# Kernel tuning notes

Measured on AMD Instinct MI355X. Metric: run time of the kernel, lower is better.

## Reference

```python
"""Hybrid bidirectional encoder trunk (DEPTH layers) applied to two request batches with shared weights.

Each layer: pre-RMSNorm -> ONE combined input projection whose columns are partitioned into
[q | k | v | ssm-input | attention-gate | ssm-gate]. Branch A is a bidirectional S5-style MIMO
complex-diagonal state-space layer (32 groups of 16 channels, 64-dim complex state per group,
ZOH discretisation, associative scan forward and backward, sum of the two directions, + D*u, then
GELU and a GLU that projects to D_MODEL). Branch B is bidirectional grouped-query attention (16 q /
4 kv heads, head_dim 64) with per-head RMS-normalised q/k and 2-D axial rotary positions over the
token grid (row = t // GRID_W, col = t % GRID_W), swept in 128-query blocks, then projected to
D_MODEL. Branches are merged by per-channel sigmoid gates computed from the normalised input, then
one output projection adds to the residual. Then pre-RMSNorm squared-ReLU MLP (4*D_MODEL).

Inputs:  x_prompt (BATCH, SEQ, D_MODEL), x_sample (DEC_BATCH, DEC_SEQ, D_MODEL), weights stacked
         with a leading DEPTH axis.
Outputs: (y_prompt (BATCH, SEQ, D_MODEL), y_sample (DEC_BATCH, DEC_SEQ, D_MODEL)).
"""
import math
import jax, jax.numpy as jnp
from jax import lax

D_MODEL = 1024
BATCH = 16
SEQ = 4096
DEPTH = 2
DEC_BATCH = 2
DEC_SEQ = 8192

GRID_W = 64
N_Q_HEADS = 16
N_KV_HEADS = 4
HEAD_DIM = 64
Q_BLOCK = 128
ROPE_THETA = 10000.0
AXIS_DIM = HEAD_DIM // 2
Q_WIDTH = N_Q_HEADS * HEAD_DIM
KV_WIDTH = N_KV_HEADS * HEAD_DIM
SSM_WIDTH = 512
SSM_GROUP = 16
N_SSM_GROUPS = SSM_WIDTH // SSM_GROUP
SSM_STATE = 64
N_DIRECTIONS = 2
STEP_MIN = 1e-3
STEP_MAX = 1e-1
D_FF = 4 * D_MODEL
EPS = 1e-6
IN_WIDTH = Q_WIDTH + 2 * KV_WIDTH + SSM_WIDTH + 2 * D_MODEL
SPLIT_POINTS = (
    Q_WIDTH,
    Q_WIDTH + KV_WIDTH,
    Q_WIDTH + 2 * KV_WIDTH,
    Q_WIDTH + 2 * KV_WIDTH + SSM_WIDTH,
    Q_WIDTH + 2 * KV_WIDTH + SSM_WIDTH + D_MODEL,
)


def rms_norm(x, gain):
    xf = x.astype(jnp.float32)
    xf = xf * lax.rsqrt(jnp.mean(xf * xf, axis=-1, keepdims=True) + EPS)
    return (xf * gain.astype(jnp.float32)).astype(x.dtype)


def axial_rope_tables(seq_len):
    """cos/sin of shape (L, HEAD_DIM//2): first AXIS_DIM//2 pairs use the row index,
    the remaining pairs use the column index."""
    rows = seq_len // GRID_W
    row_idx = jnp.broadcast_to(jnp.arange(rows)[:, None], (rows, GRID_W)).reshape(seq_len)
    col_idx = jnp.broadcast_to(jnp.arange(GRID_W)[None, :], (rows, GRID_W)).reshape(seq_len)
    inv_freq = ROPE_THETA ** (-jnp.arange(0, AXIS_DIM, 2, dtype=jnp.float32) / AXIS_DIM)
    ang_r = row_idx.astype(jnp.float32)[:, None] * inv_freq[None, :]
    ang_c = col_idx.astype(jnp.float32)[:, None] * inv_freq[None, :]
    ang = jnp.concatenate([ang_r, ang_c], axis=-1)
    return jnp.cos(ang), jnp.sin(ang)


def apply_axial_rope(x, cos, sin):
    xf = x.astype(jnp.float32).reshape(*x.shape[:-1], HEAD_DIM // 2, 2)
    x1, x2 = xf[..., 0], xf[..., 1]
    c = cos[:, None, :]
    s = sin[:, None, :]
    out = jnp.stack([x1 * c - x2 * s, x1 * s + x2 * c], axis=-1).reshape(x.shape)
    return out.astype(x.dtype)


def gqa_attention(q, k, v):
    """Bidirectional GQA swept over 128-query blocks.
    q (B, L, Hq, Dh), k/v (B, L, Hkv, Dh) -> (B, L, Hq*Dh)."""
    b, l = q.shape[0], q.shape[1]
    rep = N_Q_HEADS // N_KV_HEADS
    n_blocks = l // Q_BLOCK
    qb = q.reshape(b, n_blocks, Q_BLOCK, N_KV_HEADS, rep, HEAD_DIM).transpose(1, 0, 2, 3, 4, 5)
    scale = HEAD_DIM ** -0.5

    def block(q_blk):
        s = jnp.einsum("bqgrd,bkgd->bgrqk", q_blk, k,
                       preferred_element_type=jnp.float32) * scale
        p = jax.nn.softmax(s, axis=-1)
        return jnp.einsum("bgrqk,bkgd->bqgrd", p.astype(v.dtype), v)

    o = lax.map(block, qb)
    return o.transpose(1, 0, 2, 3, 4, 5).reshape(b, l, Q_WIDTH)


def _linear_recurrence(e1, e2):
    a1, x1 = e1
    a2, x2 = e2
    return a1 * a2, a2 * x1 + x2


def s5_bidirectional(u, lam_re, lam_im, log_step, b_re, b_im, c_re, c_im, d_skip):
    """u (B, L, SSM_WIDTH); direction-stacked params: lam (2, G, P), log_step (2, G),
    b (2, G, P, 16), c (2, G, 16, P); d_skip (SSM_WIDTH,). Returns (B, L, SSM_WIDTH)."""
    bsz, l, _ = u.shape
    uf = u.astype(jnp.float32).reshape(bsz, l, N_SSM_GROUPS, SSM_GROUP)
    lam = lax.complex(lam_re.astype(jnp.float32), lam_im.astype(jnp.float32))
    step = jnp.exp(log_step.astype(jnp.float32))
    lam_bar = jnp.exp(lam * step[..., None])
    b = lax.complex(b_re.astype(jnp.float32), b_im.astype(jnp.float32))
    b_bar = ((lam_bar - 1.0) / lam)[..., None] * b
    c = lax.complex(c_re.astype(jnp.float32), c_im.astype(jnp.float32))

    def one_sequence(useq):
        ucx = useq.astype(jnp.complex64)
        outs = []
        for direction, rev in ((0, False), (1, True)):
            bu = jnp.einsum("gpc,lgc->lgp", b_bar[direction], ucx)
            a = jnp.broadcast_to(lam_bar[direction], bu.shape)
            _, h = lax.associative_scan(_linear_recurrence, (a, bu), reverse=rev, axis=0)
            outs.append(jnp.einsum("gcp,lgp->lgc", c[direction], h).real)
        return outs[0] + outs[1]

    y = lax.map(one_sequence, uf)
    y = y + d_skip.astype(jnp.float32).reshape(N_SSM_GROUPS, SSM_GROUP) * uf
    return y.reshape(bsz, l, SSM_WIDTH).astype(u.dtype)


def encoder_layer(x, cos, sin, norm_mix, w_in, q_norm, k_norm, w_attn_proj,
                  lam_re, lam_im, log_step, b_re, b_im, c_re, c_im, d_skip,
                  w_glu_a, w_glu_b, w_out, norm_mlp, w_ff1, w_ff2):
    bsz, l, _ = x.shape
    xn = rms_norm(x, norm_mix)
    proj = xn @ w_in
    q, k, v, u, g_attn, g_ssm = jnp.split(proj, SPLIT_POINTS, axis=-1)

    q = rms_norm(q.reshape(bsz, l, N_Q_HEADS, HEAD_DIM), q_norm)
    k = rms_norm(k.reshape(bsz, l, N_KV_HEADS, HEAD_DIM), k_norm)
    q = apply_axial_rope(q, cos, sin)
    k = apply_axial_rope(k, cos, sin)
    v = v.reshape(bsz, l, N_KV_HEADS, HEAD_DIM)
    attn_out = gqa_attention(q, k, v) @ w_attn_proj

    y = jax.nn.gelu(s5_bidirectional(u, lam_re, lam_im, log_step, b_re, b_im, c_re, c_im, d_skip))
    ssm_out = (y @ w_glu_a) * jax.nn.sigmoid(y @ w_glu_b)

    merged = jax.nn.sigmoid(g_attn) * attn_out + jax.nn.sigmoid(g_ssm) * ssm_out
    x = x + merged @ w_out

    h = rms_norm(x, norm_mlp)
    x = x + jnp.square(jax.nn.relu(h @ w_ff1)) @ w_ff2
    return x


def setup_inputs(seed: int = 0) -> dict:
    key = jax.random.key(seed)
    ks = jax.random.split(key, 24)
    f32 = jnp.float32

    def normal(k, shape, scale):
        return jax.random.normal(k, shape, f32) * scale

    n_idx = jnp.arange(SSM_STATE, dtype=f32)
    lam_shape = (DEPTH, N_DIRECTIONS, N_SSM_GROUPS, SSM_STATE)
    return {
        "x_prompt": jax.random.normal(ks[0], (BATCH, SEQ, D_MODEL), f32),
        "x_sample": jax.random.normal(ks[1], (DEC_BATCH, DEC_SEQ, D_MODEL), f32),
        "norm_mix": 1.0 + normal(ks[2], (DEPTH, D_MODEL), 0.02),
        "w_in": normal(ks[3], (DEPTH, D_MODEL, IN_WIDTH), D_MODEL ** -0.5),
        "q_norm": 1.0 + normal(ks[4], (DEPTH, HEAD_DIM), 0.02),
        "k_norm": 1.0 + normal(ks[5], (DEPTH, HEAD_DIM), 0.02),
        "w_attn_proj": normal(ks[6], (DEPTH, Q_WIDTH, D_MODEL), Q_WIDTH ** -0.5),
        "ssm_lambda_re": -0.5 + normal(ks[7], lam_shape, 0.01),
        "ssm_lambda_im": math.pi * n_idx + normal(ks[8], lam_shape, 0.01),
        "ssm_log_step": jax.random.uniform(ks[9], (DEPTH, N_DIRECTIONS, N_SSM_GROUPS), f32,
                                           math.log(STEP_MIN), math.log(STEP_MAX)),
        "ssm_b_re": normal(ks[10], (DEPTH, N_DIRECTIONS, N_SSM_GROUPS, SSM_STATE, SSM_GROUP), SSM_GROUP ** -0.5),
        "ssm_b_im": normal(ks[11], (DEPTH, N_DIRECTIONS, N_SSM_GROUPS, SSM_STATE, SSM_GROUP), SSM_GROUP ** -0.5),
        "ssm_c_re": normal(ks[12], (DEPTH, N_DIRECTIONS, N_SSM_GROUPS, SSM_GROUP, SSM_STATE), SSM_STATE ** -0.5),
        "ssm_c_im": normal(ks[13], (DEPTH, N_DIRECTIONS, N_SSM_GROUPS, SSM_GROUP, SSM_STATE), SSM_STATE ** -0.5),
        "ssm_d": normal(ks[14], (DEPTH, SSM_WIDTH), 1.0),
        "w_glu_a": normal(ks[15], (DEPTH, SSM_WIDTH, D_MODEL), SSM_WIDTH ** -0.5),
        "w_glu_b": normal(ks[16], (DEPTH, SSM_WIDTH, D_MODEL), SSM_WIDTH ** -0.5),
        "w_out": normal(ks[17], (DEPTH, D_MODEL, D_MODEL), D_MODEL ** -0.5),
        "norm_mlp": 1.0 + normal(ks[18], (DEPTH, D_MODEL), 0.02),
        "w_ff1": normal(ks[19], (DEPTH, D_MODEL, D_FF), D_MODEL ** -0.5),
        "w_ff2": normal(ks[20], (DEPTH, D_FF, D_MODEL), D_FF ** -0.5),
    }


def reference(x_prompt, x_sample, norm_mix, w_in, q_norm, k_norm, w_attn_proj,
              ssm_lambda_re, ssm_lambda_im, ssm_log_step, ssm_b_re, ssm_b_im,
              ssm_c_re, ssm_c_im, ssm_d, w_glu_a, w_glu_b, w_out, norm_mlp, w_ff1, w_ff2):
    def trunk(x):
        cos, sin = axial_rope_tables(x.shape[1])
        for i in range(DEPTH):
            x = encoder_layer(
                x, cos, sin, norm_mix[i], w_in[i], q_norm[i], k_norm[i], w_attn_proj[i],
                ssm_lambda_re[i], ssm_lambda_im[i], ssm_log_step[i], ssm_b_re[i], ssm_b_im[i],
                ssm_c_re[i], ssm_c_im[i], ssm_d[i], w_glu_a[i], w_glu_b[i], w_out[i],
                norm_mlp[i], w_ff1[i], w_ff2[i])
        return x

    y_prompt = trunk(x_prompt)
    y_sample = trunk(x_sample)
    return (y_prompt, y_sample)
```

## Files before the change

### kernel.hip

```cpp
#include <hip/hip_runtime.h>
#include <hip/hip_cooperative_groups.h>
#include <cstdio>
namespace cg = cooperative_groups;

typedef unsigned short u16;
typedef __attribute__((ext_vector_type(8))) short bf16x8;
typedef __attribute__((ext_vector_type(4))) float f32x4;
typedef __attribute__((ext_vector_type(16))) float f32x16;
typedef __attribute__((ext_vector_type(4))) unsigned u32x4;
typedef __attribute__((ext_vector_type(2))) unsigned u32x2;
typedef __attribute__((ext_vector_type(2))) float f32x2;
typedef __attribute__((ext_vector_type(2))) __bf16 bf16v2;

#define DI __device__ __forceinline__
#ifndef PROBE_MASK
#define PROBE_MASK 0
#endif
#ifndef STAGGER_SLEEP
#define STAGGER_SLEEP 0
#endif
#ifndef N_LAUNCH_MODE
#define N_LAUNCH_MODE 1
#endif

constexpr int NT = 81920;
constexpr int NTP = 65536;
constexpr int NCH = 2560;
constexpr int ASTR = 768;
constexpr int NPHASE = 19;
constexpr int LDS_BYTES = 131072 + 1024;

constexpr size_t MiB = 1ull << 20;
constexpr size_t WS_WT_IN = 0;
constexpr size_t WS_WT_AP = 16 * MiB;
constexpr size_t WS_WT_GA = 20 * MiB;
constexpr size_t WS_WT_GB = 22 * MiB;
constexpr size_t WS_WT_OUT = 24 * MiB;
constexpr size_t WS_WT_FF1 = 28 * MiB;
constexpr size_t WS_WT_FF2 = 44 * MiB;
constexpr size_t WS_W1T = 60 * MiB;
constexpr size_t WS_WYT = 76 * MiB;
constexpr size_t WS_LPOW = 124 * MiB;
constexpr size_t WS_BBAR = 127 * MiB;
constexpr size_t WS_KTAB = 128 * MiB;
constexpr size_t WS_ROPE = 132 * MiB;
constexpr size_t WS_SSQ = 133 * MiB;
constexpr size_t WS_XN = 135 * MiB;
constexpr size_t WS_BIG = 295 * MiB;
constexpr size_t WS_Q = WS_BIG;
constexpr size_t WS_K = WS_BIG + 160 * MiB;
constexpr size_t WS_VT = WS_BIG + 200 * MiB;
constexpr size_t WS_ASSM = WS_BIG + 240 * MiB;
constexpr size_t WS_S = WS_BIG + 360 * MiB;
constexpr size_t WS_Y = WS_BIG + 440 * MiB;
constexpr size_t WS_ATTO = WS_BIG + 520 * MiB;
constexpr size_t WS_FF = WS_BIG;
constexpr size_t WS_END = WS_BIG + 680 * MiB;

struct P {
  const float* in[21];
  float* out;
  unsigned char* ws;
  int ph_lo, ph_hi;
};

DI u16 f2bf(float f) { unsigned u = __float_as_uint(f); u += 0x7fffu + ((u >> 16) & 1u); return (u16)(u >> 16); }
DI float bf2f(u16 h) { return __uint_as_float(((unsigned)h) << 16); }
DI unsigned pk2(float a, float b) {
  f32x2 v; v[0] = a; v[1] = b;
  bf16v2 r = __builtin_convertvector(v, bf16v2);
  return __builtin_bit_cast(unsigned, r);
}
DI float sigmoidf_(float x) { return 1.0f / (1.0f + __expf(-x)); }
DI float gelu_tanh(float x) {
  float z = 0.7978845608028654f * (x + 0.044715f * x * x * x);
  float e = __expf(2.0f * z);
  return 0.5f * x * (2.0f - 2.0f / (e + 1.0f));
}


DI void sincos_d(double x, double* sn, double* cs) {
  const double TWO_PI_HI = 6.283185307179586232e+00, TWO_PI_LO = 2.449293598294706414e-16;
  double k = rint(x * 0.15915494309189534561);
  double r = (x - k * TWO_PI_HI) - k * TWO_PI_LO;
  r *= 0.25;
  double r2 = r * r;
  double s = 1.0, c = 1.0;
  s = 1.0 - r2 / (18.0 * 19.0);
  s = 1.0 - r2 / (16.0 * 17.0) * s;
  s = 1.0 - r2 / (14.0 * 15.0) * s;
  s = 1.0 - r2 / (12.0 * 13.0) * s;
  s = 1.0 - r2 / (10.0 * 11.0) * s;
  s = 1.0 - r2 / (8.0 * 9.0) * s;
  s = 1.0 - r2 / (6.0 * 7.0) * s;
  s = 1.0 - r2 / (4.0 * 5.0) * s;
  s = 1.0 - r2 / (2.0 * 3.0) * s;
  s *= r;
  c = 1.0 - r2 / (17.0 * 18.0);
  c = 1.0 - r2 / (15.0 * 16.0) * c;
  c = 1.0 - r2 / (13.0 * 14.0) * c;
  c = 1.0 - r2 / (11.0 * 12.0) * c;
  c = 1.0 - r2 / (9.0 * 10.0) * c;
  c = 1.0 - r2 / (7.0 * 8.0) * c;
  c = 1.0 - r2 / (5.0 * 6.0) * c;
  c = 1.0 - r2 / (3.0 * 4.0) * c;
  c = 1.0 - r2 / (1.0 * 2.0) * c;
  double s2 = 2.0 * s * c, c2 = c * c - s * s;
  *sn = 2.0 * s2 * c2; *cs = c2 * c2 - s2 * s2;
}

template <class T> DI T gld(const void* q) { return *(const __attribute__((address_space(1))) T*)q; }
template <class T> DI void gst(void* q, const T v) { *(__attribute__((address_space(1))) T*)q = v; }
DI int opaque_tid() { int t = threadIdx.x; asm volatile("" : "+v"(t)); return t; }
DI const char* sgpr_ptr(const char* p) { asm("" : "+s"(p)); return p; }
#define WAIT_V(n) asm volatile("s_waitcnt vmcnt(" #n ")" ::: "memory")
#define WAIT_L(n) asm volatile("s_waitcnt lgkmcnt(" #n ")" ::: "memory")
#define BAR __builtin_amdgcn_s_barrier()
#define SCHED __builtin_amdgcn_sched_barrier(0)
#define GLDS(gp, lp) __builtin_amdgcn_global_load_lds((const unsigned*)(gp), (unsigned*)(lp), 16, 0, 0)

constexpr int GBK = 64, GHALF = 128, GHT = GHALF * GBK;
DI int lds_byte(int r, int c) {
  int st = (r >> 4) * 2 + (c >> 5), rr = r & 15, cc = c & 31, ob = rr * 64 + cc * 2;
  return st * 1024 + (ob ^ (((ob >> 9) & 1) << 5));
}
DI void stage_rc(int b, int& R, int& C) {
  int st = b / 1024, sb = b % 1024, swz = sb ^ (((sb >> 9) & 1) << 5);
  R = (st >> 1) * 16 + swz / 64; C = (st & 1) * 32 + (swz % 64) / 2;
}

typedef f32x4 AccT[2][2][4][2];

template <class Epi>
DI void gemm_tile(const u16* __restrict__ A, const u16* __restrict__ Bt, const int lda, const int ldb, const int gsB, const int tmB, const int K, Epi&& epi) {
  const int TID = opaque_tid();
  extern __shared__ __attribute__((aligned(16))) unsigned char smem[];
  u16* shm = (u16*)smem;
#define SA(b, h) (shm + ((b) * 2 + (h)) * GHT)
#define SB(b, h) (shm + (4 + (b) * 2 + (h)) * GHT)
  int R0, C0, R1, C1;
  stage_rc(TID * 16, R0, C0);
  stage_rc(TID * 16 + 8192, R1, C1);
  const unsigned voA0 = (unsigned)(R0 * lda + C0) * 2u, voA1 = (unsigned)(R1 * lda + C1) * 2u;
  const unsigned voB0 = (unsigned)(R0 * ldb + (C0 & 15) + (C0 >> 4) * gsB) * 2u, voB1 = (unsigned)(R1 * ldb + (C1 & 15) + (C1 >> 4) * gsB) * 2u;
  const int hA = GHALF * lda, hB = GHALF * ldb;
  const unsigned wid_u = __builtin_amdgcn_readfirstlane(TID >> 6);
#define STAGE_A(PTR, half, kt) do { const char* _g = sgpr_ptr((const char*)(A + (size_t)(half) * hA + (size_t)(kt) * GBK)); \
    char* _l = (char*)(PTR) + wid_u * 1024u; \
    GLDS(_g + voA0, _l); GLDS(_g + voA1, _l + 8192); } while (0)
#define STAGE_B(PTR, half, kt) do { const char* _g = sgpr_ptr((const char*)(Bt + (size_t)(half) * hB + (tmB ? (size_t)((((kt) >> 2) << 16) + (((kt) & 3) << 6)) : (size_t)(kt) * (size_t)(4 * gsB)))); \
    char* _l = (char*)(PTR) + wid_u * 1024u; \
    GLDS(_g + voB0, _l); GLDS(_g + voB1, _l + 8192); } while (0)
#define LDA(dst, b, h) for (int m = 0; m < 4; ++m) for (int k = 0; k < 2; ++k) \
    dst[m][k] = *reinterpret_cast<const bf16x8*>((char*)SA(b, h) + lds_byte(wr * 64 + m * 16 + fr, k * 32 + fq * 8))
#define LDB(dst, b, h) for (int n = 0; n < 2; ++n) for (int k = 0; k < 2; ++k) \
    dst[n][k] = *reinterpret_cast<const bf16x8*>((char*)SB(b, h) + lds_byte(wc * 32 + n * 16 + fr, k * 32 + fq * 8))
#define MMA(ai, bj, At, Bq) do { __builtin_amdgcn_s_setprio(1); \
    for (int m = 0; m < 4; ++m) for (int n = 0; n < 2; ++n) for (int k = 0; k < 2; ++k) \
      acc[ai][bj][m][n] = __builtin_amdgcn_mfma_f32_16x16x32_bf16(At[m][k], Bq[n][k], acc[ai][bj][m][n], 0, 0, 0); \
    __builtin_amdgcn_s_setprio(0); } while (0)

  const int wid = TID >> 6, lane = TID & 63, wr = wid >> 2, wc = wid & 3, fr = lane & 15, fq = lane >> 4;
  AccT acc;
#pragma unroll
  for (int a = 0; a < 2; ++a)
#pragma unroll
    for (int b = 0; b < 2; ++b)
#pragma unroll
      for (int m = 0; m < 4; ++m)
#pragma unroll
        for (int n = 0; n < 2; ++n) acc[a][b][m][n] = f32x4{0.f, 0.f, 0.f, 0.f};
  bf16x8 At[4][2], B0[2][2], B1[2][2];
  const int nt = K / GBK;
  STAGE_B(SB(0, 0), 0, 0); STAGE_A(SA(0, 0), 0, 0);
  STAGE_B(SB(0, 1), 1, 0); STAGE_A(SA(0, 1), 1, 0);
  if (wr == 1) BAR;
  WAIT_V(4); BAR;
  STAGE_B(SB(1, 0), 0, 1); STAGE_A(SA(1, 0), 0, 1); STAGE_B(SB(1, 1), 1, 1);
  WAIT_V(6); BAR;
  for (int t = 0; t < nt - 2; t += 2) {
    LDB(B0, 0, 0); SCHED; LDA(At, 0, 0); STAGE_A(SA(1, 1), 1, t + 1);
    WAIT_L(8); BAR; WAIT_L(0); MMA(0, 0, At, B0); BAR; SCHED;
    LDB(B1, 0, 1); STAGE_B(SB(0, 0), 0, t + 2);
    BAR; WAIT_L(0); MMA(0, 1, At, B1); BAR;
    LDA(At, 0, 1); STAGE_A(SA(0, 0), 0, t + 2);
    BAR; WAIT_L(0); MMA(1, 0, At, B0); BAR; SCHED;
    STAGE_B(SB(0, 1), 1, t + 2);
    WAIT_V(6); BAR; MMA(1, 1, At, B1); BAR;
    LDB(B0, 1, 0); SCHED; LDA(At, 1, 0); STAGE_A(SA(0, 1), 1, t + 2);
    WAIT_L(8); BAR; WAIT_L(0); MMA(0, 0, At, B0); BAR; SCHED;
    LDB(B1, 1, 1); STAGE_B(SB(1, 0), 0, t + 3);
    BAR; WAIT_L(0); MMA(0, 1, At, B1); BAR;
    LDA(At, 1, 1); STAGE_A(SA(1, 0), 0, t + 3);
    BAR; WAIT_L(0); MMA(1, 0, At, B0); BAR; SCHED;
    STAGE_B(SB(1, 1), 1, t + 3);
    WAIT_V(6); BAR; MMA(1, 1, At, B1); BAR;
  }
  { LDB(B0, 0, 0); LDA(At, 0, 0); STAGE_A(SA(1, 1), 1, nt - 1);
    BAR; WAIT_L(0); MMA(0, 0, At, B0); BAR;
    LDB(B1, 0, 1); BAR; WAIT_L(0); MMA(0, 1, At, B1); BAR;
    LDA(At, 0, 1); WAIT_V(4); BAR; WAIT_L(0); MMA(1, 0, At, B0); MMA(1, 1, At, B1); BAR; }
  { LDB(B0, 1, 0); LDA(At, 1, 0); WAIT_V(2); BAR; WAIT_L(0); MMA(0, 0, At, B0); BAR;
    LDB(B1, 1, 1); WAIT_V(0); BAR; WAIT_L(0); MMA(0, 1, At, B1); BAR;
    LDA(At, 1, 1); BAR; WAIT_L(0); MMA(1, 0, At, B0); MMA(1, 1, At, B1); BAR; }
  if (wr == 0) BAR;
  epi(acc);
#undef SA
#undef SB
}

template <class F>
DI void epi_for(AccT& acc, F&& f) {
  const int TID = opaque_tid();
  const int _wid = TID >> 6, _lane = TID & 63, _wr = _wid >> 2, _wc = _wid & 3, _fr = _lane & 15, _fq = _lane >> 4;
#pragma unroll
  for (int _ai = 0; _ai < 2; ++_ai)
#pragma unroll
    for (int _bj = 0; _bj < 2; ++_bj)
#pragma unroll
      for (int _m = 0; _m < 4; ++_m)
#pragma unroll
        for (int _n = 0; _n < 2; ++_n)
          f(_ai * 128 + _wr * 64 + _m * 16 + _fq * 4, _bj * 128 + _wc * 32 + _n * 16 + _fr, acc[_ai][_bj][_m][_n]);
}

DI void tile_map(int w, int ntn, int& tm, int& tn) {
  int xcd = w & 7, r = w >> 3;
  tn = r % ntn; tm = (r / ntn) * 8 + xcd;
}

DI void transpose_tile(const float* __restrict__ src, int N, u16* __restrict__ dst, int K, int tk, int tn, const float* __restrict__ gain) {
  const int TID = opaque_tid();
  extern __shared__ __attribute__((aligned(16))) unsigned char smem[];
  float* tile = (float*)smem;
  const int t = TID;
  {
    const int cs = (t & 15) * 4;
    float4 v[8];
#pragma unroll
    for (int i = 0; i < 8; ++i) v[i] = *(const float4*)(src + (size_t)(tk * 256 + (t >> 4) + 32 * i) * N + tn * 64 + cs);
#pragma unroll
    for (int i = 0; i < 8; ++i) {
      const int rk = (t >> 4) + 32 * i;
      const float gk = gain ? gain[tk * 256 + rk] : 1.0f;
      float* d = tile + rk * 65 + cs;
      d[0] = v[i].x * gk; d[1] = v[i].y * gk; d[2] = v[i].z * gk; d[3] = v[i].w * gk;
    }
  }
  __syncthreads();
  {
    const int n = t >> 3, ks = (t & 7) * 32;
#pragma unroll
    for (int j = 0; j < 4; ++j) {
      const float* q = tile + (ks + 8 * j) * 65 + n;
      u32x4 o;
      o[0] = pk2(q[0], q[65]); o[1] = pk2(q[130], q[195]); o[2] = pk2(q[260], q[325]); o[3] = pk2(q[390], q[455]);
      *(u32x4*)(dst + (size_t)(tn * 64 + n) * K + tk * 256 + ks + 8 * j) = o;
    }
  }
  __syncthreads();
}

DI void phase_prep_a(const P& p) {
  const int TID = opaque_tid();
  const int bid = blockIdx.x, nb = gridDim.x;
  for (int w = bid; w < 1920; w += nb) {
    int layer = w / 960, r = w % 960;
    const float* src; u16* dst; int K, N, tl; const float* gain = nullptr;
    if (r < 256) { src = p.in[3] + (size_t)layer * 1024 * 4096; dst = (u16*)(p.ws + WS_WT_IN) + (size_t)layer * 4096 * 1024; K = 1024; N = 4096; tl = r; gain = p.in[2] + layer * 1024; }
    else if (r < 320) { src = p.in[6] + (size_t)layer * 1024 * 1024; dst = (u16*)(p.ws + WS_WT_AP) + (size_t)layer * 1024 * 1024; K = 1024; N = 1024; tl = r - 256; }
    else if (r < 352) { src = p.in[15] + (size_t)layer * 512 * 1024; dst = (u16*)(p.ws + WS_WT_GA) + (size_t)layer * 1024 * 512; K = 512; N = 1024; tl = r - 320; }
    else if (r < 384) { src = p.in[16] + (size_t)layer * 512 * 1024; dst = (u16*)(p.ws + WS_WT_GB) + (size_t)layer * 1024 * 512; K = 512; N = 1024; tl = r - 352; }
    else if (r < 448) { src = p.in[17] + (size_t)layer * 1024 * 1024; dst = (u16*)(p.ws + WS_WT_OUT) + (size_t)layer * 1024 * 1024; K = 1024; N = 1024; tl = r - 384; }
    else if (r < 704) { src = p.in[19] + (size_t)layer * 1024 * 4096; dst = (u16*)(p.ws + WS_WT_FF1) + (size_t)layer * 4096 * 1024; K = 1024; N = 4096; tl = r - 448; gain = p.in[18] + layer * 1024; }
    else { src = p.in[20] + (size_t)layer * 4096 * 1024; dst = (u16*)(p.ws + WS_WT_FF2) + (size_t)layer * 1024 * 4096; K = 4096; N = 1024; tl = r - 704; }
    int ntn = N / 64;
    transpose_tile(src, N, dst, K, tl / ntn, tl % ntn, gain);
  }
  const int gtid = bid * 512 + TID, nth = nb * 512;
  float2* LP = (float2*)(p.ws + WS_LPOW);
  float2* BB = (float2*)(p.ws + WS_BBAR);
  for (int idx = gtid; idx < 8192 * 33; idx += nth) {
    const int i = idx / 33, tau = idx - i * 33, lg = i >> 6;
    const double step = exp((double)p.in[9][lg]);
    const double zr = (double)p.in[7][i] * step, zi = (double)p.in[8][i] * step;
    double e = exp(zr * tau), sn, cs;
    sincos_d(zi * tau, &sn, &cs);
    LP[idx] = make_float2((float)(e * cs), (float)(e * sn));
  }
  for (int idx = gtid; idx < 8192 * 16; idx += nth) {
    const int i = idx >> 4, ci = idx & 15, lg = i >> 6;
    const double step = exp((double)p.in[9][lg]);
    const double lr = p.in[7][i], li = p.in[8][i];
    const double zr = lr * step, zi = li * step;
    double e = exp(zr), sn, cs;
    sincos_d(zi, &sn, &cs);
    const double nr = e * cs - 1.0, ni = e * sn, den = lr * lr + li * li;
    const double fr = (nr * lr + ni * li) / den, fi = (ni * lr - nr * li) / den;
    const double br = p.in[10][idx], bi = p.in[11][idx];
    BB[idx] = make_float2((float)(fr * br - fi * bi), (float)(fr * bi + fi * br));
  }
  float2* RP = (float2*)(p.ws + WS_ROPE);
  for (int i = gtid; i < 128 * 16; i += nth) {
    int pos = i >> 4, f = i & 15;
    double inv = exp(-(double)(2 * f) / 32.0 * 9.210340371976184);
    double sn, cs;
    sincos_d((double)pos * inv, &sn, &cs);
    RP[i] = make_float2((float)cs, (float)sn);
  }
}

DI void phase_prep_b(const P& p) {
  const int TID = opaque_tid();
  const int gtid = blockIdx.x * 512 + TID, nth = gridDim.x * 512;
  const float2* LP = (const float2*)(p.ws + WS_LPOW);
  const float2* BB = (const float2*)(p.ws + WS_BBAR);
  float* KT = (float*)(p.ws + WS_KTAB);
  const float* cre = p.in[12];
  const float* cim = p.in[13];
  {
    extern __shared__ __attribute__((aligned(16))) unsigned char smem[];
    float2* Cs = (float2*)smem;
    float2* Bs = Cs + 1024;
    float2* Ls = Bs + 1024;
    for (int item = blockIdx.x; item < 256; item += gridDim.x) {
      const int lg = item >> 1, th = item & 1;
      for (int e = TID; e < 1024; e += 512) {
        Cs[e] = make_float2(cre[(size_t)lg * 1024 + e], cim[(size_t)lg * 1024 + e]);
        Bs[e] = BB[(size_t)lg * 1024 + e];
        Ls[e] = LP[(size_t)(lg * 64 + (e >> 4)) * 33 + th * 16 + (e & 15)];
      }
      __syncthreads();
      const int co = (TID >> 4) & 15, ci = TID & 15, tsel = TID >> 8;
// ... 458 lines not shown
      const u16* T2 = (const u16*)(p.ws + WS_ASSM) + (size_t)(tn * 256) * 1024 + tm * 256;
      if (kind == EK_M1) {
#pragma unroll 8
        for (int it = 0; it < 16; ++it) {
          int col, c; unsigned char* sl = slot_of(it, col, c);
          float f[8], a[8], r[8];
          unpack8(gld<u32x4>(T1 + (size_t)col * 1024 + c * 8), a);
          unpack8(*(const u32x4*)sl, f);
#pragma unroll
          for (int i = 0; i < 8; ++i) r[i] = f[i] * a[i];
          *(u32x4*)sl = pack8(r);
        }
      } else if (kind == EK_M2) {
#pragma unroll 8
        for (int it = 0; it < 16; ++it) {
          int col, c; unsigned char* sl = slot_of(it, col, c);
          float f[8], a[8], r[8];
          unpack8(gld<u32x4>(T1 + (size_t)col * 1024 + c * 8), a);
          unpack8(*(const u32x4*)sl, f);
          const float tr = lrs[col];
#pragma unroll
          for (int i = 0; i < 8; ++i) r[i] = sigmoidf_(f[i] * tr) * a[i];
          *(u32x4*)sl = pack8(r);
        }
      } else {
#pragma unroll 8
        for (int it = 0; it < 16; ++it) {
          int col, c; unsigned char* sl = slot_of(it, col, c);
          float f[8], a[8], b[8], r[8];
          unpack8(gld<u32x4>(T1 + (size_t)col * 1024 + c * 8), a);
          unpack8(gld<u32x4>(T2 + (size_t)col * 1024 + c * 8), b);
          unpack8(*(const u32x4*)sl, f);
#pragma unroll
          for (int i = 0; i < 8; ++i) r[i] = b[i] * f[i] + a[i];
          *(u32x4*)sl = pack8(r);
        }
      }
    } else if (kind == EK_Y) {
      const int g = tn / 10, ch0 = (tn % 10) * 256;
      const float* dsk = p.in[14] + layer * 512 + g * 16 + (TID & 1) * 8;
      const f32x4 d0 = *(const f32x4*)dsk, d1 = *(const f32x4*)(dsk + 4);
      const u16* UU = (const u16*)(p.ws + WS_ASSM) + ((size_t)g * NCH + ch0) * ASTR + tm * 256;
#pragma unroll 8
      for (int it = 0; it < 16; ++it) {
        int col, c; unsigned char* sl = slot_of(it, col, c);
        float f[8], u[8], r[8];
        unpack8(gld<u32x4>(UU + (size_t)col * ASTR + c * 8), u);
        unpack8(*(const u32x4*)sl, f);
#pragma unroll
        for (int i = 0; i < 4; ++i) { r[i] = gelu_tanh(f[i] + d0[i] * u[i]); r[4 + i] = gelu_tanh(f[4 + i] + d1[i] * u[4 + i]); }
        *(u32x4*)sl = pack8(r);
      }
    } else {
      const float* gn = (kind == EK_Q ? p.in[4] : p.in[5]) + layer * 64 + (TID & 7) * 8;
      const f32x4 g0 = *(const f32x4*)gn, g1 = *(const f32x4*)(gn + 4);
      const float qs = (kind == EK_Q) ? 0.125f * 1.4426950408889634f : 1.0f;
      const int i0 = (TID & 7) * 4;
#pragma unroll 4
      for (int it = 0; it < 16; ++it) {
        int col, c; unsigned char* sl = slot_of(it, col, c);
        const int tok = tn * 256 + col;
        const int pos = tok < NTP ? (tok & 4095) : ((tok - NTP) & 8191);
        const float* rp = (const float*)(p.ws + WS_ROPE) + 2 * ((i0 < 16) ? (pos >> 6) * 16 + i0 : (pos & 63) * 16 + i0 - 16);
        const f32x4 cs0 = gld<f32x4>(rp), cs1 = gld<f32x4>(rp + 4);
        float f[8], r[8];
        unpack8(*(const u32x4*)sl, f);
        const float tr = lrs[col];
        float ss = 0.f;
#pragma unroll
        for (int i = 0; i < 8; ++i) { f[i] *= tr; ss += f[i] * f[i]; }
        ss += __shfl_xor(ss, 1); ss += __shfl_xor(ss, 2); ss += __shfl_xor(ss, 4);
        const float rstd = rsqrtf(ss * (1.0f / 64.0f) + 1e-6f) * qs;
        const float x0 = f[0] * rstd * g0[0], x1 = f[1] * rstd * g0[1], x2 = f[2] * rstd * g0[2], x3 = f[3] * rstd * g0[3];
        const float x4 = f[4] * rstd * g1[0], x5 = f[5] * rstd * g1[1], x6 = f[6] * rstd * g1[2], x7 = f[7] * rstd * g1[3];
        r[0] = x0 * cs0[0] - x1 * cs0[1]; r[1] = x0 * cs0[1] + x1 * cs0[0];
        r[2] = x2 * cs0[2] - x3 * cs0[3]; r[3] = x2 * cs0[3] + x3 * cs0[2];
        r[4] = x4 * cs1[0] - x5 * cs1[1]; r[5] = x4 * cs1[1] + x5 * cs1[0];
        r[6] = x6 * cs1[2] - x7 * cs1[3]; r[7] = x6 * cs1[3] + x7 * cs1[2];
        *(u32x4*)sl = pack8(r);
      }
    }
#pragma unroll 4
    for (int it = 0; it < 16; ++it) {
      int col, c; unsigned char* sl = slot_of(it, col, c);
      const u32x4 v = *(const u32x4*)sl;
      u16* dst;
      if (kind == EK_Q) dst = (u16*)(p.ws + WS_Q) + (size_t)(tn * 256 + col) * 1024 + (tm * 4 + (c >> 3)) * 64 + (c & 7) * 8;
      else if (kind == EK_K) dst = (u16*)(p.ws + WS_K) + ((size_t)(c >> 3) * NT + tn * 256 + col) * 64 + (c & 7) * 8;
      else if (kind == EK_Y) dst = (u16*)(p.ws + WS_Y) + (size_t)(tn / 10) * NT * 16 + (size_t)((tn % 10) * 256 + col) * 512 + tm * 256 + c * 8;
      else dst = (u16*)(p.ws + WS_Q) + (size_t)(tn * 256 + col) * 1024 + tm * 256 + c * 8;
      gst<u32x4>(dst, v);
    }
    __syncthreads();
    return;
  }
  if (kind == EK_OUT || kind == EK_FF2) {
    const int cc = tm * 256 + (TID & 31) * 8;
#pragma unroll 1
    for (int it0 = 0; it0 < 16; it0 += 4) {
      f32x4 X0[4], X1[4];
#pragma unroll
      for (int k = 0; k < 4; ++k) {
        const int tok = tn * 256 + (((it0 + k) * 512 + TID) >> 5);
        const float* x = (kind == EK_OUT) ? xrow(p, layer, tok) + cc : p.out + (size_t)tok * 1024 + cc;
        X0[k] = gld<f32x4>(x); X1[k] = gld<f32x4>(x + 4);
      }
#pragma unroll
      for (int k = 0; k < 4; ++k) {
        const int q = (it0 + k) * 512 + TID;
        const int col = q >> 5, c = q & 31;
        const int tok = tn * 256 + col;
        float f[8], r[8];
        unpack8(*(const u32x4*)(smem + col * 512 + ((c ^ (col & 31)) << 4)), f);
        float* o = p.out + (size_t)tok * 1024 + cc;
        f32x4 o0, o1;
        float ss = 0.f;
#pragma unroll
        for (int i = 0; i < 4; ++i) { o0[i] = X0[k][i] + f[i]; o1[i] = X1[k][i] + f[4 + i]; r[i] = o0[i]; r[4 + i] = o1[i]; ss += o0[i] * o0[i] + o1[i] * o1[i]; }
        gst<f32x4>(o, o0); gst<f32x4>(o + 4, o1);
        gst<u32x4>((u16*)(p.ws + WS_XN) + (size_t)tok * 1024 + cc, pack8(r));
        ss += __shfl_xor(ss, 1); ss += __shfl_xor(ss, 2); ss += __shfl_xor(ss, 4); ss += __shfl_xor(ss, 8); ss += __shfl_xor(ss, 16);
        if (c == 0) ((float*)(p.ws + WS_SSQ))[(size_t)tm * NT + tok] = ss;
      }
    }
    __syncthreads();
    return;
  }
#pragma unroll 2
  for (int it = 0; it < nit; ++it) {
    const int q = it * 512 + TID;
    int col = q >> 5, c = q & 31;
    if (kind == EK_U) { col = (q >> 1) & 255; c = ((q >> 9) << 1) | (q & 1); }
    const u32x4 sv = *(const u32x4*)(smem + col * 512 + ((c ^ (col & 31)) << 4));
    float f[8], r[8];
    unpack8(sv, f);
#if PROBE_MASK
    if (kind == -2) { if (f[0] > 1e30f) *(u32x4*)(p.ws + WS_FF) = sv; continue; }
#endif
    switch (kind) {
      case EK_V: {
        {
          const int tok0 = tn * 256 + c * 8;
#pragma unroll
          for (int i = 0; i < 8; ++i) r[i] = f[i] * lrs[c * 8 + i];
          gst<u32x4>((u16*)(p.ws + WS_VT) + (size_t)col * NT + tok0, pack8(r));
        }
      } break;
      case EK_U: {
        const int tok = tn * 256 + col, g = (tm - 6) * 16 + (c >> 1);
        const float tr = lrs[col];
#pragma unroll
        for (int i = 0; i < 8; ++i) r[i] = f[i] * tr;
        gst<u32x4>((u16*)(p.ws + WS_ASSM) + ((size_t)g * NCH + (tok >> 5)) * ASTR + (tok & 31) * 16 + (c & 1) * 8, pack8(r));
      } break;
      case EK_M0: case EK_M3: {
        const size_t o = (size_t)(tn * 256 + col) * 1024 + tm * 256 + c * 8;
        const float tr = (kind == EK_M3) ? lrs[col] : 1.0f;
#pragma unroll
        for (int i = 0; i < 8; ++i) r[i] = sigmoidf_(f[i] * tr);
        gst<u32x4>((kind == EK_M3 ? (u16*)(p.ws + WS_ASSM) : (u16*)(p.ws + WS_Q)) + o, pack8(r));
      } break;
      case EK_FF1: {
        const float tr = lrs[col];
#pragma unroll
        for (int i = 0; i < 8; ++i) { const float a = fmaxf(f[i] * tr, 0.f); r[i] = a * a; }
        gst<u32x4>((u16*)(p.ws + WS_FF) + ((size_t)(tn * 16 + tm) << 16) + col * 256 + c * 8, pack8(r));
      } break;
    }
  }
  __syncthreads();
}

DI void make_job(const P& pin, int layer, int s, int w, int step, Job& jb) {
  struct { unsigned char* ws; } p;
  p.ws = pin.ws;
  asm volatile("" : "+s"(p.ws));
  const u16* XN = (const u16*)(p.ws + WS_XN);
  jb.layer = layer; jb.gsB = 16; jb.tmB = 0;
  if (s == 1) {
    int g = w / 10;
    jb.A = (const u16*)(p.ws + WS_W1T) + ((size_t)layer * 32 + g) * 256 * 512;
    jb.Bt = (const u16*)(p.ws + WS_ASSM) + (size_t)w * 256 * ASTR;
    jb.lda = 512; jb.ldb = ASTR; jb.K = 512; jb.kind = EK_S; jb.tm = 0; jb.tn = w;
    return;
  }
  if (s == 3) {
    int gc = w >> 1, rt = w & 1, g = gc / 10;
    jb.A = (const u16*)(p.ws + WS_WYT) + (((size_t)layer * 32 + g) * 512 + rt * 256) * ASTR;
    jb.Bt = (const u16*)(p.ws + WS_ASSM) + (size_t)gc * 256 * ASTR;
    jb.lda = ASTR; jb.ldb = ASTR; jb.K = ASTR; jb.kind = EK_Y; jb.tm = rt; jb.tn = gc;
    return;
  }
  const int nft = (s == 0) ? 8 : (s == 6) ? 16 : 4;
  int tt, ft; tile_map(w, nft, tt, ft);
  if (s == 6) {
    const int xcd = w & 7, r = w >> 3, blk = r >> 5, i = r & 31;
    ft = (blk & 1) * 8 + (i & 7);
    tt = ((blk >> 1) * 4 + (i >> 3)) * 8 + xcd;
  }
  jb.tm = ft; jb.tn = tt;
  jb.lda = 1024; jb.ldb = 1024; jb.K = 1024;
  if (s == 0) {
    const u16* W = (const u16*)(p.ws + WS_WT_IN) + (size_t)layer * 4096 * 1024 + (size_t)ft * 256 * 1024;
    const u16* X = XN + (size_t)tt * 256 * 1024;
    if (ft == 5) { jb.A = X; jb.Bt = W; jb.kind = EK_V; }
    else { jb.A = W; jb.Bt = X; jb.kind = ft < 4 ? EK_Q : ft == 4 ? EK_K : EK_U; }
  } else if (s == 4) {
    jb.kind = EK_M0 + step;
    if (step < 2) {
      jb.A = (const u16*)(p.ws + (step == 0 ? WS_WT_GB : WS_WT_GA)) + (size_t)layer * 1024 * 512 + (size_t)ft * 256 * 512;
      jb.Bt = (const u16*)(p.ws + WS_Y) + (size_t)tt * 256 * 16;
      jb.lda = 512; jb.ldb = 16; jb.gsB = NT * 16; jb.K = 512;
    } else if (step < 4) {
      jb.A = (const u16*)(p.ws + WS_WT_IN) + (size_t)layer * 4096 * 1024 + (size_t)((step == 2 ? 3072 : 2048) + ft * 256) * 1024;
      jb.Bt = XN + (size_t)tt * 256 * 1024;
    } else {
      jb.A = (const u16*)(p.ws + WS_WT_AP) + (size_t)layer * 1024 * 1024 + (size_t)ft * 256 * 1024;
      jb.Bt = (const u16*)(p.ws + WS_ATTO) + (size_t)tt * 256 * 1024;
    }
  } else if (s == 5) {
    jb.A = (const u16*)(p.ws + WS_WT_OUT) + (size_t)layer * 1024 * 1024 + (size_t)ft * 256 * 1024;
    jb.Bt = (const u16*)(p.ws + WS_Q) + (size_t)tt * 256 * 1024; jb.kind = EK_OUT;
  } else if (s == 6) {
    jb.A = (const u16*)(p.ws + WS_WT_FF1) + (size_t)layer * 4096 * 1024 + (size_t)ft * 256 * 1024;
    jb.Bt = XN + (size_t)tt * 256 * 1024; jb.kind = EK_FF1;
  } else {
    jb.A = (const u16*)(p.ws + WS_WT_FF2) + (size_t)layer * 1024 * 4096 + (size_t)ft * 256 * 4096;
    jb.Bt = (const u16*)(p.ws + WS_FF) + ((size_t)tt * 16 << 16);
    jb.lda = 4096; jb.ldb = 256; jb.tmB = 1; jb.K = 4096; jb.kind = EK_FF2;
  }
}

DI void phase_jobs(const P& p, int layer, int s, int probe = 0) {
  int nitems, nsteps = 1, nattn = 0;
  switch (s) {
    case 0: nitems = 2560; break;
    case 1: nitems = 320; break;
    case 3: nitems = 3200; nattn = 2560; break;
    case 4: nitems = 1280; nsteps = 5; break;
    case 5: nitems = 1280; break;
    case 6: nitems = 5120; break;
    default: nitems = 1280; break;
  }
#if STAGGER_SLEEP
  if (s != 3) {
    const int slot = (blockIdx.x >> 3) & 31;
    for (int i = 0; i < slot; ++i) __builtin_amdgcn_s_sleep(STAGGER_SLEEP);
  }
#endif
  for (int w = blockIdx.x; w < nitems; w += gridDim.x) {
    if (w < nattn) {
      int seq_start, L, head, qb;
      if (w < 512) {
        int xcd = w & 7, r = w >> 3;
        int seq = xcd >> 2, kvh = xcd & 3;
        seq_start = NTP + seq * 8192; L = 8192; head = kvh * 4 + (r >> 4); qb = r & 15;
      } else {
        int w2 = w - 512, xcd = w2 & 7, r = w2 >> 3;
        int grp = (r >> 5) * 8 + xcd, within = r & 31;
        int seq = grp >> 2, kvh = grp & 3;
        seq_start = seq * 4096; L = 4096; head = kvh * 4 + (within >> 3); qb = within & 7;
      }
      attn_item(p, layer, seq_start, L, head, qb);
    } else {
      for (int step = 0; step < nsteps; ++step) {
        Job jb;
        make_job(p, layer, s, w - nattn, step, jb);
#if PROBE_MASK
        if (probe == 2 || probe == 3) jb.kind = -1;
        if (probe == 3) jb.K = jb.K / 2;
#endif
        gemm_tile(jb.A, jb.Bt, jb.lda, jb.ldb, jb.gsB, jb.tmB, jb.K, [&](AccT& acc) {
          int w2 = w - nattn, st2 = step;
          asm volatile("" : "+s"(w2), "+s"(st2));
          Job j2;
          make_job(p, layer, s, w2, st2, j2);
#if PROBE_MASK
          if (probe == 2 || probe == 3) j2.kind = -1;
          if (probe == 4) j2.kind = -2;
          if (probe == 6) j2.layer |= 256;
          if (probe == 7) j2.layer |= 512;
          if (probe == 8) j2.layer |= 1024 | 2048;
          if (probe == 9) j2.layer |= 1024;
          if (probe == 10) j2.layer |= 1024 | 4096;
          if (probe == 11) j2.layer |= 1024 | 8192;
          if (probe == 12) j2.layer |= 1024 | 2048 | 16384;
          if (probe == 5) j2.kind = -3;
#endif
          run_epilogue(p, j2, acc);
        });
      }
    }
  }
}

DI void run_phase(const P& pin, int ph, int probe = 0) {
  P p = pin;
  asm volatile("" : "+s"(p.ws), "+s"(p.out));
  int layer = (ph - 3) / 8, s = (ph - 3) % 8;
  if (s == 2) phase_scan(p, layer);
  else phase_jobs(p, layer, s, probe);
}

__global__ void __launch_bounds__(512, 2) mega_coop(P p) {
  cg::grid_group grid = cg::this_grid();
  phase_prep_a(p);
  grid.sync();
  phase_prep_b(p);
  grid.sync();
  phase_prep_c(p);
  phase_convert(p, p.in[0], p.in[1]);
  grid.sync();
  for (int ph = 3; ph < NPHASE; ++ph) {
    if ((ph - 3) % 8 == 2) continue;
    run_phase(p, ph);
#if PROBE_MASK
    {
      const int s_ = (ph - 3) % 8;
      bool rep = false;
      if ((PROBE_MASK & 1) && s_ == 3) rep = true;
      if ((PROBE_MASK & 2) && (s_ == 0 || s_ == 4 || s_ == 6)) rep = true;
      if ((PROBE_MASK & 4) && (s_ == 1 || s_ == 2)) rep = true;
      if ((PROBE_MASK & 8) && s_ == 6) run_phase(p, ph, (PROBE_MASK >> 4));
      if (rep) run_phase(p, ph);
    }
#endif
    if (ph + 1 < NPHASE) grid.sync();
  }
}
#if N_LAUNCH_MODE == 0
__global__ void __launch_bounds__(512, 2) mega_one(P p) {
  run_phase(p, p.ph_lo);
}
#endif

extern "C" void kernel_launch(void* const* d_in, const int* in_sizes, int n_in, void* d_out, int out_size, void* d_ws, size_t ws_size,
                              hipStream_t stream) {
  static int grid = 0;
  if (grid == 0) {
    if (n_in != 21 || ws_size < WS_END) { fprintf(stderr, "kernel_launch: unexpected n_in %d / ws_size %zu (need %zu)\n", n_in, ws_size, (size_t)WS_END); grid = -1; return; }
    int dev = 0, cus = 0, per_cu = 0;
    hipGetDevice(&dev);
    hipDeviceGetAttribute(&cus, hipDeviceAttributeMultiprocessorCount, dev);
    hipFuncSetAttribute((const void*)mega_coop, hipFuncAttributeMaxDynamicSharedMemorySize, LDS_BYTES);
#if N_LAUNCH_MODE == 0
    hipFuncSetAttribute((const void*)mega_one, hipFuncAttributeMaxDynamicSharedMemorySize, LDS_BYTES);
#endif
    hipOccupancyMaxActiveBlocksPerMultiprocessor(&per_cu, (const void*)mega_coop, 512, LDS_BYTES);
    if (per_cu < 1) { fprintf(stderr, "kernel_launch: occupancy query says %d blocks/CU\n", per_cu); per_cu = 1; }
    (void)hipGetLastError();
    grid = cus * 1;
  }
  if (grid < 0) return;
  P p{};
  for (int i = 0; i < 21; ++i) p.in[i] = (const float*)d_in[i];
  p.out = (float*)d_out;
  p.ws = (unsigned char*)d_ws;
#if N_LAUNCH_MODE == 1
  p.ph_lo = 0; p.ph_hi = NPHASE;
  void* args[] = {&p};
  hipError_t e = hipLaunchCooperativeKernel((const void*)mega_coop, dim3(grid), dim3(512), args, LDS_BYTES, stream);
  if (e != hipSuccess) fprintf(stderr, "cooperative launch failed: %s (grid %d)\n", hipGetErrorString(e), grid);
#else
  for (int ph = 0; ph < NPHASE; ++ph) {
    p.ph_lo = ph; p.ph_hi = ph + 1;
    hipLaunchKernelGGL(mega_one, dim3(grid), dim3(512), LDS_BYTES, stream, p);
  }
#endif
}
```

Baseline: 10.24 ms.

## Replace cooperative grid.sync with hierarchical per-XCD atomic barrier

Swaps the cooperative-groups grid barrier between phases for a custom two-level barrier. Blocks first arrive on a per-XCD counter, and the last arriver on each XCD then arrives on a global top counter. Block counts per XCD are discovered at startup and cached in LDS, and the barrier words are zeroed with a memset before each launch. The aim is to reduce contention and latency of grid-wide synchronisation across the chiplets. In exchange it relies on hardware-register XCC IDs and bounded spin loops whose timeout could silently break ordering.

```diff
diff --git a/kernel.hip b/kernel.hip
--- a/kernel.hip
+++ b/kernel.hip
@@ -28,7 +28,7 @@
 constexpr int NCH = 2560;
 constexpr int ASTR = 768;
 constexpr int NPHASE = 19;
-constexpr int LDS_BYTES = 131072 + 1024;
+constexpr int LDS_BYTES = 131072 + 1024 + 16;
 
 constexpr size_t MiB = 1ull << 20;
 constexpr size_t WS_WT_IN = 0;
@@ -1093,15 +1093,68 @@
   else phase_jobs(p, layer, s, probe);
 }
 
+constexpr size_t WS_BAR = WS_ROPE + 512 * 1024;
+#define XB_XCNT(j) (256 + 64 * (j))
+#define XB_XSUB(j) (1280 + 64 * (j))
+#define XB_XGEN(j) (2304 + 64 * (j))
+#define XB_TOP 3328
+#define XB_TOPGEN 3392
+#define XB_WORDS 3456
+DI unsigned xb_ld(unsigned* q) { return __hip_atomic_load(q, __ATOMIC_RELAXED, __HIP_MEMORY_SCOPE_AGENT); }
+DI unsigned xb_add(unsigned* q, unsigned v) { return __hip_atomic_fetch_add(q, v, __ATOMIC_RELAXED, __HIP_MEMORY_SCOPE_AGENT); }
+DI unsigned xb_xcc_id() { return (unsigned)__builtin_amdgcn_s_getreg((3 << 11) | 20) & 0xFu; }
+#define XB_SPIN(cond) do { unsigned _sp = 0; while ((cond) && ++_sp < (1u << 22)) __builtin_amdgcn_s_sleep(1); } while (0)
+DI void xcd_bar(unsigned char* ws) {
+  unsigned* bar = (unsigned*)(ws + WS_BAR);
+  const unsigned x = xb_xcc_id();
+  extern __shared__ __attribute__((aligned(16))) unsigned char smem[];
+  asm volatile("s_waitcnt vmcnt(0)" ::: "memory");
+  __syncthreads();
+  if (threadIdx.x == 0) {
+    __builtin_amdgcn_s_waitcnt(0);
+    volatile unsigned* st = (volatile unsigned*)(smem + 132096);
+    const unsigned nloc = st[0], nx = st[1];
+    const unsigned old = xb_add(&bar[XB_XSUB(x)], 1u);
+    const unsigned gen = old / nloc;
+    if (old + 1u == (gen + 1u) * nloc) {
+      __builtin_amdgcn_fence(__ATOMIC_RELEASE, "agent");
+      asm volatile("s_waitcnt vmcnt(0)" ::: "memory");
+      const unsigned og = xb_add(&bar[XB_TOP], 1u);
+      const unsigned tg = og / nx;
+      if (og + 1u == (tg + 1u) * nx) xb_add(&bar[XB_TOPGEN], 1u);
+      else XB_SPIN(xb_ld(&bar[XB_TOPGEN]) == tg);
+      __builtin_amdgcn_fence(__ATOMIC_ACQUIRE, "agent");
+      xb_add(&bar[XB_XGEN(x)], 1u);
+      asm volatile("s_waitcnt vmcnt(0)" ::: "memory");
+    } else {
+      XB_SPIN(xb_ld(&bar[XB_XGEN(x)]) == gen);
+      __builtin_amdgcn_fence(__ATOMIC_ACQUIRE, "agent");
+      asm volatile("s_waitcnt vmcnt(0)" ::: "memory");
+    }
+  }
+  __syncthreads();
+}
+
 __global__ void __launch_bounds__(512, 2) mega_coop(P p) {
   cg::grid_group grid = cg::this_grid();
+  if (threadIdx.x == 0) (void)xb_add(&((unsigned*)(p.ws + WS_BAR))[XB_XCNT(xb_xcc_id())], 1u);
   phase_prep_a(p);
   grid.sync();
+  if (threadIdx.x == 0) {
+    extern __shared__ __attribute__((aligned(16))) unsigned char smem_[];
+    unsigned* bar = (unsigned*)(p.ws + WS_BAR);
+    const unsigned xcc = xb_xcc_id();
+    unsigned mine = 0, cnt = 0;
+    for (unsigned j = 0; j < 16; ++j) { const unsigned c = xb_ld(&bar[XB_XCNT(j)]); cnt += c > 0u ? 1u : 0u; mine = j == xcc ? c : mine; }
+    volatile unsigned* st = (volatile unsigned*)(smem_ + 132096);
+    st[0] = mine > 0u ? mine : 1u; st[1] = cnt > 0u ? cnt : 1u;
+  }
+  __syncthreads();
   phase_prep_b(p);
-  grid.sync();
+  xcd_bar(p.ws);
   phase_prep_c(p);
   phase_convert(p, p.in[0], p.in[1]);
-  grid.sync();
+  xcd_bar(p.ws);
   for (int ph = 3; ph < NPHASE; ++ph) {
     if ((ph - 3) % 8 == 2) continue;
     run_phase(p, ph);
@@ -1116,7 +1169,7 @@
       if (rep) run_phase(p, ph);
     }
 #endif
-    if (ph + 1 < NPHASE) grid.sync();
+    if (ph + 1 < NPHASE) xcd_bar(p.ws);
   }
 }
 #if N_LAUNCH_MODE == 0
@@ -1150,6 +1203,7 @@
 #if N_LAUNCH_MODE == 1
   p.ph_lo = 0; p.ph_hi = NPHASE;
   void* args[] = {&p};
+  if (hipMemsetAsync((unsigned char*)d_ws + WS_BAR, 0, 16384, stream) != hipSuccess) { fprintf(stderr, "kernel_launch: barrier memset failed\n"); return; }
   hipError_t e = hipLaunchCooperativeKernel((const void*)mega_coop, dim3(grid), dim3(512), args, LDS_BYTES, stream);
   if (e != hipSuccess) fprintf(stderr, "cooperative launch failed: %s (grid %d)\n", hipGetErrorString(e), grid);
 #else
```

New measurement: 10.10 ms. Within noise of the previous version (-1.4%).
